# Performance work log

Hardware: AMD Instinct MI355X
Metric: run time of the kernel (lower is better)

Reference implementation:

```python
"""One layer of a hybrid decoder trunk with parallel head groups (Hymba-style), followed by the final RMSNorm.

Inputs:
  x   (BATCH, SEQ, D_MODEL) float32  residual stream
  mem (BATCH, MEM_LEN, D_MODEL) float32  fixed memory tokens
  plus learned parameters (see setup_inputs).
Output: (BATCH, SEQ, D_MODEL).

Per layer:
  1. x += W_out( concat[ norm(dilated-window attention heads), norm(short gated conv channels) ] ),
     with both head groups cut from ONE combined input projection of rmsnorm(x).
  2. x += 4-head cross-attention from rmsnorm(x) into rmsnorm(mem).
  3. x += squared-ReLU MLP(rmsnorm(x)).
Then a final RMSNorm.
"""
import math
import jax, jax.numpy as jnp
from jax import lax

D_MODEL = 1024
BATCH = 8
SEQ = 4096
DEPTH = 1

MEM_LEN = 256
ATT_WIDTH = D_MODEL // 2
HEAD_DIM = 64
N_ATT_HEADS = ATT_WIDTH // HEAD_DIM
CONV_WIDTH = D_MODEL - ATT_WIDTH
CONV_K = 3
DILATED_PATTERNS = ((128, 1), (512, 4), (2048, 16))
N_MEM_HEADS = 4
MEM_HEAD_DIM = D_MODEL // N_MEM_HEADS
D_FF = 4 * D_MODEL
NORM_EPS = 1e-6
NEG_INF = -1e30
IN_COLS = 3 * ATT_WIDTH + 3 * CONV_WIDTH


def rms_norm(x, g):
    xf = x.astype(jnp.float32)
    y = xf * lax.rsqrt(jnp.mean(xf * xf, axis=-1, keepdims=True) + NORM_EPS)
    return (y * g.astype(jnp.float32)).astype(x.dtype)


def dilated_window_attention(q, k, v, window, dilation):
    """Causal dilated sliding-window attention, NoPE.
    q, k, v: (B, S, H, E). Query t attends to keys t - j*dilation, j = 0..window//dilation.
    Keys are gathered by stride: positions are regrouped by residue mod dilation, giving
    subsequences on which the pattern is a plain causal band of window//dilation steps,
    evaluated as banded blocks (current block + previous block).
    Returns output (B, S, H, E) and log softmax denominator (B, S, H) in float32."""
    b, s, h, e = q.shape
    steps = window // dilation
    span = steps * dilation
    s_pad = -(-s // span) * span
    nb = s_pad // span
    pad = ((0, 0), (0, s_pad - s), (0, 0), (0, 0))

    def blocks(t):
        return jnp.pad(t, pad).reshape(b, nb, steps, dilation, h, e)

    def with_prev(t):
        prev = jnp.pad(t, ((0, 0), (1, 0), (0, 0), (0, 0), (0, 0), (0, 0)))[:, :-1]
        return jnp.concatenate([prev, t], axis=2)

    qb = blocks(q)
    kk = with_prev(blocks(k))
    vv = with_prev(blocks(v))
    scale = 1.0 / math.sqrt(e)
    scores = jnp.einsum('bnqrhe,bnkrhe->bnrhqk', qb, kk).astype(jnp.float32) * scale
    i = jnp.arange(steps)[:, None]
    j = jnp.arange(2 * steps)[None, :]
    band = (j >= i) & (j <= i + steps)
    has_prev = (jnp.arange(nb) > 0)[:, None, None]
    valid = band[None] & (has_prev | (j[None] >= steps))
    scores = jnp.where(valid[None, :, None, None], scores, NEG_INF)
    lse = jax.nn.logsumexp(scores, axis=-1)
    p = jnp.exp(scores - lse[..., None]).astype(v.dtype)
    o = jnp.einsum('bnrhqk,bnkrhe->bnqrhe', p, vv)
    o = o.reshape(b, s_pad, h, e)[:, :s]
    lse = jnp.transpose(lse, (0, 1, 4, 2, 3)).reshape(b, s_pad, h)[:, :s]
    return o, lse


def short_gated_conv(bg, cg, xc, conv_w):
    """y = B * causal_depthwise_conv3(C * x); inputs (B, S, CONV_WIDTH), conv_w (CONV_K, CONV_WIDTH)."""
    u = cg * xc
    up = jnp.pad(u, ((0, 0), (CONV_K - 1, 0), (0, 0)))
    s = u.shape[1]
    conv = sum(up[:, tap:tap + s] * conv_w[tap] for tap in range(CONV_K))
    return bg * conv


def hybrid_mixer(h, w_in, conv_w, g_attn_out, g_conv_out, w_out):
    b, s, _ = h.shape
    proj = h @ w_in
    q, k, v, bg, cg, xc = jnp.split(proj, 6, axis=-1)
    q = q.reshape(b, s, N_ATT_HEADS, HEAD_DIM)
    k = k.reshape(b, s, N_ATT_HEADS, HEAD_DIM)
    v = v.reshape(b, s, N_ATT_HEADS, HEAD_DIM)
    outs, lses = [], []
    for window, dilation in DILATED_PATTERNS:
        o, lse = dilated_window_attention(q, k, v, window, dilation)
        outs.append(o)
        lses.append(lse)
    mix_w = jax.nn.softmax(jnp.stack(lses, axis=0), axis=0)
    attn = jnp.einsum('pbsh,pbshe->bshe', mix_w, jnp.stack(outs, axis=0).astype(jnp.float32))
    attn = attn.astype(h.dtype).reshape(b, s, ATT_WIDTH)
    conv = short_gated_conv(bg, cg, xc, conv_w)
    merged = jnp.concatenate([rms_norm(attn, g_attn_out), rms_norm(conv, g_conv_out)], axis=-1)
    return merged @ w_out


def memory_cross_attention(h, mem_n, w_q_mem, w_kv_mem, w_o_mem):
    b, s, _ = h.shape
    q = (h @ w_q_mem).reshape(b, s, N_MEM_HEADS, MEM_HEAD_DIM)
    kv = mem_n @ w_kv_mem
    k, v = jnp.split(kv, 2, axis=-1)
    k = k.reshape(b, MEM_LEN, N_MEM_HEADS, MEM_HEAD_DIM)
    v = v.reshape(b, MEM_LEN, N_MEM_HEADS, MEM_HEAD_DIM)
    scores = jnp.einsum('bshe,bmhe->bhsm', q, k).astype(jnp.float32) / math.sqrt(MEM_HEAD_DIM)
    p = jax.nn.softmax(scores, axis=-1).astype(v.dtype)
    o = jnp.einsum('bhsm,bmhe->bshe', p, v).reshape(b, s, D_MODEL)
    return o @ w_o_mem


def squared_relu_mlp(h, w_up, w_down):
    a = jax.nn.relu(h @ w_up)
    return (a * a) @ w_down


def setup_inputs(seed: int = 0) -> dict:
    key = jax.random.key(seed)
    ks = jax.random.split(key, 17)
    f32 = jnp.float32

    def dense(k, fan_in, shape, gain=1.0):
        return jax.random.normal(k, shape, f32) * (gain * fan_in ** -0.5)

    def gain(k, n):
        return 1.0 + 0.02 * jax.random.normal(k, (n,), f32)

    return {
        "x": jax.random.normal(ks[0], (BATCH, SEQ, D_MODEL), f32),
        "mem": jax.random.normal(ks[1], (BATCH, MEM_LEN, D_MODEL), f32),
        "g_mix": gain(ks[2], D_MODEL),
        "w_in": dense(ks[3], D_MODEL, (D_MODEL, IN_COLS)),
        "conv_w": dense(ks[4], CONV_K, (CONV_K, CONV_WIDTH)),
        "g_attn_out": gain(ks[5], ATT_WIDTH),
        "g_conv_out": gain(ks[6], CONV_WIDTH),
        "w_out": dense(ks[7], D_MODEL, (D_MODEL, D_MODEL), 0.5),
        "g_xattn": gain(ks[8], D_MODEL),
        "g_mem": gain(ks[9], D_MODEL),
        "w_q_mem": dense(ks[10], D_MODEL, (D_MODEL, D_MODEL)),
        "w_kv_mem": dense(ks[11], D_MODEL, (D_MODEL, 2 * D_MODEL)),
        "w_o_mem": dense(ks[12], D_MODEL, (D_MODEL, D_MODEL), 0.5),
        "g_mlp": gain(ks[13], D_MODEL),
        "w_up": dense(ks[14], D_MODEL, (D_MODEL, D_FF)),
        "w_down": dense(ks[15], D_FF, (D_FF, D_MODEL), 0.5),
        "g_final": gain(ks[16], D_MODEL),
    }


def reference(x, mem, g_mix, w_in, conv_w, g_attn_out, g_conv_out, w_out,
              g_xattn, g_mem, w_q_mem, w_kv_mem, w_o_mem,
              g_mlp, w_up, w_down, g_final):
    for _ in range(DEPTH):
        x = x + hybrid_mixer(rms_norm(x, g_mix), w_in, conv_w, g_attn_out, g_conv_out, w_out)
        x = x + memory_cross_attention(rms_norm(x, g_xattn), rms_norm(mem, g_mem),
                                       w_q_mem, w_kv_mem, w_o_mem)
        x = x + squared_relu_mlp(rms_norm(x, g_mlp), w_up, w_down)
    return rms_norm(x, g_final)
```

## Files before the change

### kernel.hip

```cpp
#include <hip/hip_runtime.h>
#include <hip/hip_cooperative_groups.h>
#include <cstdio>
#include <cstdint>
namespace cg = cooperative_groups;

#ifndef N_LAUNCHES
#define N_LAUNCHES 1
#endif
#ifndef NAIVE_ATTN
#define NAIVE_ATTN 0
#endif

namespace pg8 {
#define PG8_LAS __attribute__((address_space(3)))
typedef unsigned short bf16_t;
typedef short bf16x8 __attribute__((ext_vector_type(8)));
typedef float f32x4 __attribute__((ext_vector_type(4)));
typedef unsigned u32x4 __attribute__((ext_vector_type(4)));
constexpr int BM = 256, BK = 64, HALF = 128, HTB = HALF * BK * 2  , STAGE_BYTES = 8 * HTB, NXCD = 8, WGM = 8;

__host__ __device__ __forceinline__ int lds_byte(int r, int c) { const int st = (r >> 4) * 2 + (c >> 5), rr = r & 15, cc = c & 31, ob = rr * 64 + cc * 2; return st * 1024 + (ob ^ (((ob >> 9) & 1) << 5)); }
__host__ __device__ __forceinline__ void stage_rc(int b, int& R, int& C) { const int st = b / 1024, sb = b % 1024, swz = sb ^ (((sb >> 9) & 1) << 5); R = (st >> 1) * 16 + swz / 64; C = (st & 1) * 32 + (swz % 64) / 2; }
__host__ __device__ __forceinline__ int perm32(int rho) { const int n = rho >> 4, i = rho & 15; return 8 * (i >> 2) + 4 * n + (i & 3); }

// ... 188 lines not shown
            PG8_WAIT_V(8); PG8_WAIT_L(0); PG8_BAR; PG8_MMA(1, 0, At, B0); PG8_MMA(1, 1, At, B1); PG8_BAR; PG8_SCHED;
            } else {
            PG8_LDB(B0, 0, 0); PG8_SCHED; PG8_LDA(At, 0, 0); PG8_STAGE(PG8_SA(1, 1), a1 + hstepA, voffA);
            PG8_WAIT_L(8); PG8_BAR; PG8_WAIT_L(0); PG8_MMA(0, 0, At, B0); PG8_BAR; PG8_SCHED;
            PG8_LDB(B1, 0, 1); PG8_STAGE(PG8_SB(0, 0), b2, voffB);
            PG8_BAR; PG8_WAIT_L(0); PG8_MMA(0, 1, At, B1); PG8_BAR;
            PG8_LDA(At, 0, 1); PG8_STAGE(PG8_SA(0, 0), a2, voffA);
            PG8_BAR; PG8_WAIT_L(0); PG8_MMA(1, 0, At, B0); PG8_BAR; PG8_SCHED;
            PG8_STAGE(PG8_SB(0, 1), b2 + hstepB, voffB);
            PG8_WAIT_V(6); PG8_BAR; PG8_MMA(1, 1, At, B1); PG8_BAR;
            PG8_LDB(B0, 1, 0); PG8_SCHED; PG8_LDA(At, 1, 0); PG8_STAGE(PG8_SA(0, 1), a2 + hstepA, voffA);
            PG8_WAIT_L(8); PG8_BAR; PG8_WAIT_L(0); PG8_MMA(0, 0, At, B0); PG8_BAR; PG8_SCHED;
            PG8_LDB(B1, 1, 1); PG8_STAGE(PG8_SB(1, 0), b3, voffB);
            PG8_BAR; PG8_WAIT_L(0); PG8_MMA(0, 1, At, B1); PG8_BAR;
            PG8_LDA(At, 1, 1); PG8_STAGE(PG8_SA(1, 0), a3, voffA);
            PG8_BAR; PG8_WAIT_L(0); PG8_MMA(1, 0, At, B0); PG8_BAR; PG8_SCHED;
            PG8_STAGE(PG8_SB(1, 1), b3 + hstepB, voffB);
            PG8_WAIT_V(6); PG8_BAR; PG8_MMA(1, 1, At, B1); PG8_BAR;
            }
        }
        if constexpr (ALIGN_EPI) { if (wr == 0) PG8_BAR; }
        if constexpr (!Epi::AFTER_DRAIN) { E(acc, cur, wr, wc, fr, fq); S.done(cur); }
        if (!has_next) break;
#pragma unroll
        for (int a = 0; a < 2; ++a)
#pragma unroll
            for (int b = 0; b < 2; ++b)
#pragma unroll
                for (int m = 0; m < 4; ++m)
#pragma unroll
                    for (int n = 0; n < 2; ++n) acc[a][b][m][n] = (f32x4){0.f, 0.f, 0.f, 0.f};
        cur = nxt; cA = nA; cB = nB; ++ui;
        if constexpr (ALIGN_EPI) { if (wr == 1) PG8_BAR; }
    }
    PG8_WAIT_V(0);
    if constexpr (!ALIGN_EPI) { if (wr == 0) PG8_BAR; }
    PG8_BAR;
    if constexpr (Epi::AFTER_DRAIN) { E.fused(acc, cur, wr, wc, fr, fq, lds, wid, lane); S.done(cur); }
#undef PG8_SA
#undef PG8_SB
#undef PG8_STAGE
#undef PG8_LDA
#undef PG8_LDB
#undef PG8_MMA
#undef PG8_WAIT_V
#undef PG8_WAIT_L
#undef PG8_BAR
#undef PG8_SCHED
}}

struct SchedStd {
    pg8::StaticOrder so; const char* A; const char* B; size_t tA, tB, bstride; int bshift;
    __device__ __forceinline__ void init(const void* A_, int lda, const void* B_, int ldb, int M, int N, int G, int c, int bshift_ = 30, size_t bstride_ = 0) {
        so.init(M, N, G, c); A = (const char*)A_; B = (const char*)B_; tA = (size_t)256 * lda * 2; tB = (size_t)256 * ldb * 2; bshift = bshift_; bstride = bstride_; }
    __device__ __forceinline__ bool next(int i, pg8::Unit& u) const { if (!so.next(i, u)) return false; u.a = A + (size_t)u.pm * tA; u.b = B + (size_t)u.pn * tB + (size_t)(u.pm >> bshift) * bstride; return true; }
    __device__ __forceinline__ void a_ready(const pg8::Unit&) const {}
    __device__ __forceinline__ void done(const pg8::Unit&) const {}
};
struct SchedMt {
    int G, c; const char* KV; const char* WqS;
    __device__ __forceinline__ bool next(int i, pg8::Unit& u) const { const int L = i * G + c; if (L >= 128) return false; const int b = L >> 4, h = (L >> 2) & 3, pn = L & 3;
        u.pm = b * 4 + h; u.pn = pn; u.a = KV + ((size_t)(b * 256) * 2048 + h * 256) * 2; u.b = WqS + ((size_t)pn * 256 * 1024 + h * 256) * 2; return true; }
    __device__ __forceinline__ void a_ready(const pg8::Unit&) const {}
    __device__ __forceinline__ void done(const pg8::Unit&) const {}
};
struct SchedNt {
    int G, c; const char* KV; const char* WoT;
    __device__ __forceinline__ bool next(int i, pg8::Unit& u) const { const int L = i * G + ((c + G / 2) % G); if (L >= 128) return false; const int b = L >> 4, pmc = (L >> 2) & 3, h = L & 3;
        u.pm = b * 4 + pmc; u.pn = h; u.a = WoT + ((size_t)pmc * 256 * 1024 + h * 256) * 2; u.b = KV + ((size_t)(b * 256) * 2048 + 1024 + h * 256) * 2; return true; }
    __device__ __forceinline__ void a_ready(const pg8::Unit&) const {}
    __device__ __forceinline__ void done(const pg8::Unit&) const {}
};

constexpr int NB = 8, SEQ = 4096, DM = 1024, MTOK = NB * SEQ, MEMLEN = 256, MMEM = NB * MEMLEN, INC = 3072, FF = 4096, AW = 512;
constexpr float EPS = 1e-6f, LOG2E = 1.4426950408889634f;
constexpr int NWAVES = 8;
constexpr size_t MiB = 1u << 20;
constexpr size_t WS_WIN = 1 * MiB, WS_WOUT = 7 * MiB, WS_WQS = 9 * MiB, WS_WKV = 11 * MiB, WS_WO = 15 * MiB, WS_WUP = 17 * MiB, WS_WDN = 25 * MiB;
constexpr size_t WS_MEMN = 33 * MiB, WS_KV = 37 * MiB, WS_MT = 45 * MiB, WS_NT = 61 * MiB, WS_SS1 = 77 * MiB, WS_SS2 = 79 * MiB;
constexpr size_t WS_H1 = 96 * MiB;
constexpr size_t WS_PROJ = 160 * MiB;
constexpr size_t WS_MRG = 352 * MiB;
constexpr size_t WS_HID = 96 * MiB;
constexpr size_t WS_END = 416 * MiB;
constexpr int RING_BYTES = 131072, XCH_OFF = RING_BYTES, LDS_BYTES = RING_BYTES + 8192 + 4096;

#define LAS __attribute__((address_space(3)))
typedef unsigned short bf16;
typedef float f32x4 __attribute__((ext_vector_type(4)));
typedef unsigned u32x4 __attribute__((ext_vector_type(4)));
typedef unsigned u32x2 __attribute__((ext_vector_type(2)));
#define LDS_WAIT() asm volatile("s_waitcnt lgkmcnt(0)" ::: "memory")
__device__ __forceinline__ unsigned f2bf(float f) { unsigned u = __builtin_bit_cast(unsigned, f); return (u + 0x7fffu + ((u >> 16) & 1u)) >> 16; }
__device__ __forceinline__ unsigned pk2(float lo, float hi) { return f2bf(lo) | (f2bf(hi) << 16); }
__device__ __forceinline__ float bf2f(unsigned v) { return __uint_as_float(v << 16); }
__device__ __forceinline__ float wave_sum(float v) {
#pragma unroll
    for (int o = 1; o < 64; o <<= 1) v += __shfl_xor(v, o);
    return v;
}

__device__ __forceinline__ void p0_transpose_item(const float* W, int K, int N, bf16* WT, const float* gain, LAS float* scr, int item, int lane) {
    const int nblk = N / 32, kb = item / nblk, nb = item % nblk, k0 = 64 * kb, n0 = 32 * nb;
#pragma unroll 8
    for (int i = 0; i < 32; ++i) { const int kk = 2 * i + (lane >> 5); const float g = gain ? gain[k0 + kk] : 1.0f; scr[kk * 33 + (lane & 31)] = W[(size_t)(k0 + kk) * N + n0 + (lane & 31)] * g; }
    LDS_WAIT(); asm volatile("" ::: "memory");
    const int c = lane & 7;
#pragma unroll
    for (int j = 0; j < 4; ++j) { const int n = (lane >> 3) + 8 * j; const LAS float* s = scr + (8 * c) * 33 + n;
        u32x4 o; o.x = pk2(s[0 * 33], s[1 * 33]); o.y = pk2(s[2 * 33], s[3 * 33]); o.z = pk2(s[4 * 33], s[5 * 33]); o.w = pk2(s[6 * 33], s[7 * 33]);
        *(u32x4*)(WT + (size_t)(n0 + n) * K + k0 + 8 * c) = o; }
    LDS_WAIT(); asm volatile("" ::: "memory");
}
__device__ __forceinline__ void rms_row_to_bf16(const float* xrow, const float* g, bf16* orow, int lane) {
    const f32x4* xr = (const f32x4*)xrow + lane; const f32x4* gr = (const f32x4*)g + lane;
    f32x4 v[4]; float s = 0.f;
#pragma unroll
    for (int j = 0; j < 4; ++j) { v[j] = xr[64 * j]; s += (v[j][0] * v[j][0] + v[j][1] * v[j][1]) + (v[j][2] * v[j][2] + v[j][3] * v[j][3]); }
    const float rs = 1.0f / sqrtf(wave_sum(s) * (1.0f / 1024.0f) + EPS);
    u32x2* o8 = (u32x2*)orow + lane;
#pragma unroll
    for (int j = 0; j < 4; ++j) { const f32x4 gv = gr[64 * j]; u32x2 o; o.x = pk2(v[j][0] * rs * gv[0], v[j][1] * rs * gv[1]); o.y = pk2(v[j][2] * rs * gv[2], v[j][3] * rs * gv[3]); o8[64 * j] = o; }
}

struct Args { const float* in[17]; float* out; unsigned char* ws; int ph_lo, ph_hi; };
enum { I_X = 0, I_MEM, I_GMIX, I_WIN, I_CONVW, I_GATT, I_GCONV, I_WOUT, I_GX, I_GMEM, I_WQ, I_WKV, I_WO, I_GMLP, I_WUP, I_WDN, I_GFIN };

__device__ __forceinline__ void p0_prologue(const Args& a, LAS unsigned char* lds, int gw, int NGW, int wave, int lane) {
    unsigned char* ws = a.ws;
    LAS float* scr = (LAS float*)(lds + wave * 16384);
    constexpr int I_IN = 16 * 96, I_OUT = 16 * 32, I_KV = 16 * 64, I_O = 16 * 32, I_UP = 16 * 128, I_DN = 64 * 32;
    constexpr int NITEMS = I_IN + I_OUT + I_KV + I_O + I_UP + I_DN;
    for (int it = gw; it < NITEMS; it += NGW) {
        int r = it;
        if (r < I_IN) { p0_transpose_item(a.in[I_WIN], 1024, 3072, (bf16*)(ws + WS_WIN), nullptr, scr, r, lane); continue; } r -= I_IN;
        if (r < I_OUT) { p0_transpose_item(a.in[I_WOUT], 1024, 1024, (bf16*)(ws + WS_WOUT), nullptr, scr, r, lane); continue; } r -= I_OUT;
        if (r < I_KV) { p0_transpose_item(a.in[I_WKV], 1024, 2048, (bf16*)(ws + WS_WKV), nullptr, scr, r, lane); continue; } r -= I_KV;
        if (r < I_O) { p0_transpose_item(a.in[I_WO], 1024, 1024, (bf16*)(ws + WS_WO), nullptr, scr, r, lane); continue; } r -= I_O;
        if (r < I_UP) { p0_transpose_item(a.in[I_WUP], 1024, 4096, (bf16*)(ws + WS_WUP), a.in[I_GMLP], scr, r, lane); continue; } r -= I_UP;
        p0_transpose_item(a.in[I_WDN], 4096, 1024, (bf16*)(ws + WS_WDN), nullptr, scr, r, lane);
    }
    for (int c = gw; c < 1024; c += NGW) { const float g = a.in[I_GX][c]; const f32x4* wr_ = (const f32x4*)(a.in[I_WQ] + (size_t)c * 1024) + lane; u32x2* o8 = (u32x2*)((bf16*)(ws + WS_WQS) + (size_t)c * 1024) + lane;
#pragma unroll
        for (int j = 0; j < 4; ++j) { const f32x4 v = wr_[64 * j]; u32x2 o; o.x = pk2(v[0] * g, v[1] * g); o.y = pk2(v[2] * g, v[3] * g); o8[64 * j] = o; } }
    for (int m = gw; m < MMEM; m += NGW) rms_row_to_bf16(a.in[I_MEM] + (size_t)m * 1024, a.in[I_GMEM], (bf16*)(ws + WS_MEMN) + (size_t)m * 1024, lane);
    for (int m = gw; m < MTOK; m += NGW) rms_row_to_bf16(a.in[I_X] + (size_t)m * 1024, a.in[I_GMIX], (bf16*)(ws + WS_H1) + (size_t)m * 1024, lane);
}

__device__ __forceinline__ void unpack8(const u32x4 w, float (&f)[8]) {
#pragma unroll
    for (int i = 0; i < 4; ++i) { f[2 * i] = __uint_as_float(w[i] << 16); f[2 * i + 1] = __uint_as_float(w[i] & 0xffff0000u); }
}
__device__ __forceinline__ void conv_part(const bf16* proj, const float* conv_w, const float* g_c, bf16* merged, int token, int lane) {
    const int t = token & (SEQ - 1); const bf16* prow = proj + (size_t)token * INC; const int c0 = 8 * lane;
    float bg[8], cg0[8], xc0[8], cg1[8], xc1[8], cg2[8], xc2[8];
    unpack8(*(const u32x4*)(prow + 1536 + c0), bg); unpack8(*(const u32x4*)(prow + 2048 + c0), cg0); unpack8(*(const u32x4*)(prow + 2560 + c0), xc0);
    const u32x4 z = {0u, 0u, 0u, 0u};
    unpack8(t >= 1 ? *(const u32x4*)(prow - INC + 2048 + c0) : z, cg1); unpack8(t >= 1 ? *(const u32x4*)(prow - INC + 2560 + c0) : z, xc1);
    unpack8(t >= 2 ? *(const u32x4*)(prow - 2 * INC + 2048 + c0) : z, cg2); unpack8(t >= 2 ? *(const u32x4*)(prow - 2 * INC + 2560 + c0) : z, xc2);
    float y[8]; float ss = 0.f;
#pragma unroll
    for (int e = 0; e < 8; ++e) { const float w0 = conv_w[c0 + e], w1 = conv_w[512 + c0 + e], w2 = conv_w[1024 + c0 + e];
        y[e] = bg[e] * (w0 * (cg2[e] * xc2[e]) + w1 * (cg1[e] * xc1[e]) + w2 * (cg0[e] * xc0[e])); ss += y[e] * y[e]; }
    const float rs = 1.0f / sqrtf(wave_sum(ss) * (1.0f / 512.0f) + EPS);
    u32x4 o;
#pragma unroll
    for (int i = 0; i < 4; ++i) o[i] = pk2(y[2 * i] * rs * g_c[c0 + 2 * i], y[2 * i + 1] * rs * g_c[c0 + 2 * i + 1]);
// ... 53 lines not shown
#pragma unroll
          for (int d0 = 0; d0 < 4; ++d0) qf[d0] = *(const bf16x8*)(qrow + d0 * 16); }
        f32x16 o0 = {0.f}, o1 = {0.f};
#pragma unroll
        for (int i = 0; i < 16; ++i) { o0[i] = 0.f; o1[i] = 0.f; }
        float m_run = -1.0e20f, l = 0.f;
#pragma unroll 1
        for (int p = 0; p < 3; ++p) {
            const int dsh = 4 - 2 * p, dil = 1 << dsh, qs = 1 << (2 * p), ntile = (p == 0) ? 5 : (p == 1) ? 8 : 20;
            const int emin = -(base_t >> dsh);
            const int ehi = qs * r32, elo = max(ehi - 128, emin);
            const unsigned rng = (unsigned)(ehi - elo);
            int c = max(0, (emin + 128) >> 5);
            bf16x8 kf[4]; u32x4 vv[4];
#define P2_LOAD(cc) do { const int e0_ = -128 + 32 * (cc); \
                { int tk = base_t + (e0_ + r32) * dil; tk = min(max(tk, 0), SEQ - 1); const bf16* kp = pb + (size_t)tk * INC + 512 + h * 64 + hi * 8; \
                  _Pragma("unroll") for (int d0 = 0; d0 < 4; ++d0) kf[d0] = *(const bf16x8*)(kp + d0 * 16); } \
                _Pragma("unroll") for (int j = 0; j < 4; ++j) { int tv = base_t + (e0_ + (lane >> 3) + 8 * j) * dil; tv = min(max(tv, 0), SEQ - 1); \
                  vv[j] = *(const u32x4*)(pb + (size_t)tv * INC + 1024 + h * 64 + (lane & 7) * 8); } } while (0)
            P2_LOAD(c);
#pragma unroll 1
            for (; c < ntile; ++c) {
                bf16x8 kc[4]; u32x4 vc[4];
#pragma unroll
                for (int j = 0; j < 4; ++j) { kc[j] = kf[j]; vc[j] = vv[j]; }
                if (c + 1 < ntile) P2_LOAD(c + 1);
                f32x16 pt;
#pragma unroll
                for (int i = 0; i < 16; ++i) pt[i] = 0.f;
#pragma unroll
                for (int d0 = 0; d0 < 4; ++d0) pt = __builtin_amdgcn_mfma_f32_32x32x16_bf16(kc[d0], qf[d0], pt, 0, 0, 0);
                const int x = -128 + 32 * c - elo + 4 * hi;
                float mx = -1.0e30f;
#pragma unroll
                for (int i = 0; i < 16; ++i) { const unsigned y = (unsigned)(x + (i & 3) + 8 * (i >> 2)); pt[i] = (y <= rng) ? pt[i] : -1.0e30f; mx = fmaxf(mx, pt[i]); }
                mx = swap32_max(mx);
                const float mn = fmaxf(m_run, mx), f = exp2f(m_run - mn); m_run = mn;
                float rsum = 0.f;
#pragma unroll
                for (int i = 0; i < 16; ++i) { pt[i] = exp2f(pt[i] - mn); rsum += pt[i]; }
                l = l * f + rsum;
#pragma unroll
                for (int i = 0; i < 16; ++i) { o0[i] *= f; o1[i] *= f; }
#pragma unroll
                for (int j = 0; j < 4; ++j) *(LAS u32x4*)(vbuf + vw_off + j * 512) = vc[j];
                const bf16x8 pf0 = packp(pt, 0), pf1 = packp(pt, 8);
#pragma unroll
                for (int ks = 0; ks < 2; ++ks) {
                    const s16x4 a0 = vtr(vbuf + vr_off + ks * 1024), a1 = vtr(vbuf + vr_off + ks * 1024 + 512);
                    const s16x4 b0 = vtr(vbuf + vr_off + 2048 + ks * 1024), b1 = vtr(vbuf + vr_off + 2048 + ks * 1024 + 512);
                    const bf16x8 v0 = {a0[0], a0[1], a0[2], a0[3], a1[0], a1[1], a1[2], a1[3]}, v1 = {b0[0], b0[1], b0[2], b0[3], b1[0], b1[1], b1[2], b1[3]};
                    o0 = __builtin_amdgcn_mfma_f32_32x32x16_bf16(v0, ks ? pf1 : pf0, o0, 0, 0, 0);
                    o1 = __builtin_amdgcn_mfma_f32_32x32x16_bf16(v1, ks ? pf1 : pf0, o1, 0, 0, 0);
                }
            }
#undef P2_LOAD
        }
        l = swap32_sum(l);
        const float inv = 1.0f / l;
        float ss = 0.f;
#pragma unroll
        for (int i = 0; i < 16; ++i) { o0[i] *= inv; o1[i] *= inv; ss += o0[i] * o0[i] + o1[i] * o1[i]; }
        ss = swap32_sum(ss);
        LAS float* sq = ssq + (it & 1) * 256;
        if (hi == 0) sq[h * 32 + r32] = ss;
        __syncthreads();
        float tot = 0.f;
#pragma unroll
        for (int hh = 0; hh < 8; ++hh) tot += sq[hh * 32 + r32];
        const float rs = 1.0f / sqrtf(tot * (1.0f / 512.0f) + EPS);
        const size_t token = (size_t)b * SEQ + base_t + 16 * r32;
        bf16* mrow = merged + token * 1024 + h * 64 + 4 * hi;
        const float* gp = g_a + h * 64 + 4 * hi;
#pragma unroll
        for (int g4 = 0; g4 < 4; ++g4) {
            const f32x4 ga = *(const f32x4*)(gp + 8 * g4), gb = *(const f32x4*)(gp + 32 + 8 * g4);
            u32x2 wa, wb;
            wa.x = pg8::cvt_pk_bf16(o0[4 * g4] * rs * ga[0], o0[4 * g4 + 1] * rs * ga[1]); wa.y = pg8::cvt_pk_bf16(o0[4 * g4 + 2] * rs * ga[2], o0[4 * g4 + 3] * rs * ga[3]);
            wb.x = pg8::cvt_pk_bf16(o1[4 * g4] * rs * gb[0], o1[4 * g4 + 1] * rs * gb[1]); wb.y = pg8::cvt_pk_bf16(o1[4 * g4 + 2] * rs * gb[2], o1[4 * g4 + 3] * rs * gb[3]);
            *(u32x2*)(mrow + 8 * g4) = wa; *(u32x2*)(mrow + 32 + 8 * g4) = wb;
        }
#pragma unroll 1
        for (int k = 0; k < 4; ++k) conv_part(proj, conv_w, g_c, merged, (int)((size_t)b * SEQ + base_t + 16 * (wave * 4 + k)), lane);
    }
}
__device__ __forceinline__ void p8_final(float* out, const float* g, int gw, int NGW, int lane) {
    for (int m = gw; m < MTOK; m += NGW) {
        f32x4* xr = (f32x4*)(out + (size_t)m * 1024) + lane; const f32x4* gr = (const f32x4*)g + lane;
        f32x4 v[4]; float s = 0.f;
#pragma unroll
        for (int j = 0; j < 4; ++j) { v[j] = xr[64 * j]; s += (v[j][0] * v[j][0] + v[j][1] * v[j][1]) + (v[j][2] * v[j][2] + v[j][3] * v[j][3]); }
        const float rs = 1.0f / sqrtf(wave_sum(s) * (1.0f / 1024.0f) + EPS);
#pragma unroll
        for (int j = 0; j < 4; ++j) xr[64 * j] = v[j] * rs * gr[64 * j];
    }
}

#define RLX_AGENT __ATOMIC_RELAXED, __HIP_MEMORY_SCOPE_AGENT
#define XB_TMO      128
#define XB_XCNT(j)  (256  + 64 * (j))
#define XB_XSUB(j)  (1280 + 64 * (j))
#define XB_XGEN(j)  (2304 + 64 * (j))
#define XB_TOP      3328
#define XB_TOPGEN   3392
#define XCD_BAR_WORDS 3456
#define XB_SPIN_CAP (1u << 18)

__device__ __forceinline__ unsigned xb_ld(unsigned* p)              { return __hip_atomic_load(p, __ATOMIC_RELAXED, __HIP_MEMORY_SCOPE_AGENT); }
__device__ __forceinline__ unsigned xb_add(unsigned* p, unsigned v) { return __hip_atomic_fetch_add(p, v, __ATOMIC_RELAXED, __HIP_MEMORY_SCOPE_AGENT); }
__device__ __forceinline__ unsigned xb_xcc_id() { return (unsigned)__builtin_amdgcn_s_getreg((3 << 11) | 20) & 0xFu; }
#define XB_SPIN(cond, bar) do { unsigned _sp = 0; while (cond) { __builtin_amdgcn_s_sleep(1); \
    if ((++_sp & 255u) == 0u) { if (xb_ld(&(bar)[XB_TMO])) break; if (_sp > XB_SPIN_CAP) { atomicAdd(&(bar)[XB_TMO], 1u); break; } } } } while (0)

struct XcdBarrier {
    unsigned* bar; unsigned x;
    volatile LAS unsigned* st;
};

__device__ __forceinline__ XcdBarrier xcd_barrier_post(unsigned* bar, volatile LAS unsigned* st) {
    XcdBarrier b; b.bar = bar; b.x = xb_xcc_id(); b.st = st;
    if (threadIdx.x == 0) (void)xb_add(&bar[XB_XCNT(b.x)], 1u);
    return b;
}
__device__ __forceinline__ void xcd_barrier_complete(unsigned* bar, unsigned x, unsigned& nloc, unsigned& nx) {
    const unsigned G = gridDim.x * gridDim.y * gridDim.z;
    unsigned sum, cnt, mine, sp = 0u;
    for (;;) {
        sum = 0u; cnt = 0u; mine = 0u;
#pragma unroll
        for (unsigned j = 0; j < 16; ++j) { const unsigned c = xb_ld(&bar[XB_XCNT(j)]); sum += c; cnt += (c > 0u) ? 1u : 0u; mine = (j == x) ? c : mine; }
        if (sum == G) break;
        __builtin_amdgcn_s_sleep(1);
        if ((++sp & 255u) == 0u) { if (xb_ld(&bar[XB_TMO])) break; if (sp > XB_SPIN_CAP) { atomicAdd(&bar[XB_TMO], 1u); break; } }
    }
    nloc = mine > 0u ? mine : 1u; nx = cnt > 0u ? cnt : 1u;
}

__device__ __forceinline__ void xcd_barrier(const XcdBarrier& b) {
    asm volatile("s_waitcnt vmcnt(0)" ::: "memory");
    __syncthreads();
    if (threadIdx.x == 0) {
        unsigned* bar = b.bar;
        __builtin_amdgcn_s_waitcnt(0);
        unsigned nloc = b.st[0], nx = b.st[1];
        if (nloc == 0u) { xcd_barrier_complete(bar, b.x, nloc, nx); b.st[0] = nloc; b.st[1] = nx; }
        const unsigned old = xb_add(&bar[XB_XSUB(b.x)], 1u);
        const unsigned gen = old / nloc;
        if (old + 1u == (gen + 1u) * nloc) {
            __builtin_amdgcn_fence(__ATOMIC_RELEASE, "agent");
            asm volatile("s_waitcnt vmcnt(0)" ::: "memory");
            const unsigned og = xb_add(&bar[XB_TOP], 1u);
            const unsigned tg = og / nx;
            if (og + 1u == (tg + 1u) * nx) xb_add(&bar[XB_TOPGEN], 1u);
            else XB_SPIN(xb_ld(&bar[XB_TOPGEN]) == tg, bar);
            __builtin_amdgcn_fence(__ATOMIC_ACQUIRE, "agent");
            xb_add(&bar[XB_XGEN(b.x)], 1u);
            asm volatile("s_waitcnt vmcnt(0)" ::: "memory");
        } else {
            XB_SPIN(xb_ld(&bar[XB_XGEN(b.x)]) == gen, bar);
            __builtin_amdgcn_fence(__ATOMIC_ACQUIRE, "agent");
            asm volatile("s_waitcnt vmcnt(0)" ::: "memory");
        }
    }
    __syncthreads();
}
constexpr int NPHASE = 9;
#ifndef DUP_PHASE
#define DUP_PHASE -1
#endif
#define NREP(k) ((k) == DUP_PHASE ? 2 : 1)
__global__ void __launch_bounds__(NWAVES * 64, 2) mega(Args a) {
    extern __shared__ __attribute__((aligned(16))) unsigned char lds_raw[];
    LAS unsigned char* lds = (LAS unsigned char*)lds_raw;
    const int wave = __builtin_amdgcn_readfirstlane((int)threadIdx.x >> 6);
#define LANE() ({ int t_ = threadIdx.x; asm volatile("" : "+v"(t_)); t_ & 63; })
    const int G = gridDim.x, bx = blockIdx.x;
    const int gw = bx * NWAVES + wave, NGW = G * NWAVES;
    unsigned char* ws = a.ws;
    const int lo = a.ph_lo, hi = a.ph_hi;
    if (lo < 0) cg::this_grid().sync();
    volatile LAS unsigned* MISC = (volatile LAS unsigned*)(lds + XCH_OFF + 8192);
    if (threadIdx.x < 64) MISC[threadIdx.x] = 0u;
    __syncthreads();
    XcdBarrier bar; bar.bar = (unsigned*)ws; bar.x = 0; bar.st = nullptr;
    if (hi - lo > 1) bar = xcd_barrier_post((unsigned*)ws, MISC + 8);
#define IN(k) (lo <= (k) && (k) < hi)
#define SEAM(k) do { if (IN(k) && IN((k) + 1)) xcd_barrier(bar); } while (0)
    bf16* const H1 = (bf16*)(ws + WS_H1); bf16* const PROJ = (bf16*)(ws + WS_PROJ); bf16* const MRG = (bf16*)(ws + WS_MRG); bf16* const HID = (bf16*)(ws + WS_HID);
    bf16* const KV = (bf16*)(ws + WS_KV); bf16* const MT = (bf16*)(ws + WS_MT); bf16* const NT = (bf16*)(ws + WS_NT);
    float* const SS1 = (float*)(ws + WS_SS1); float* const SS2 = (float*)(ws + WS_SS2);

    if (IN(0)) for (int rep = 0; rep < NREP(0); ++rep) { p0_prologue(a, lds, gw, NGW, wave, LANE()); __syncthreads(); }
    SEAM(0);
    if (IN(1)) for (int rep = 0; rep < NREP(1); ++rep) {
        { pg8::Gemm g{1024, 1024, 1024}; SchedStd S; S.init(H1, 1024, ws + WS_WIN, 1024, MTOK, INC, G, bx); pg8::EpiStore E{PROJ, INC, 2, 0.125f * LOG2E};
          pg8::gemm_phase<pg8::EpiStore, SchedStd, true, true>(lds, g, S, E); }
        { pg8::Gemm g{1024, 1024, 1024}; SchedStd S; S.init(ws + WS_MEMN, 1024, ws + WS_WKV, 1024, MMEM, 2048, G, bx); pg8::EpiStore E{KV, 2048, 0, 1.0f};
          pg8::gemm_phase<pg8::EpiStore, SchedStd, true, true>(lds, g, S, E); }
    }
    SEAM(1);
    if (IN(2)) for (int rep = 0; rep < NREP(2); ++rep) {
        int k256 = 256; asm volatile("" : "+s"(k256));
        { pg8::Gemm g{k256, 2048, 1024}; SchedMt S{G, bx, (const char*)KV, (const char*)(ws + WS_WQS)}; pg8::EpiStore E{MT, 1024, 0, 1.0f};
          pg8::gemm_phase<pg8::EpiStore, SchedMt, true, true>(lds, g, S, E); }
        { pg8::Gemm g{k256, 1024, 2048}; SchedNt S{G, bx, (const char*)KV, (const char*)(ws + WS_WO)}; pg8::EpiStore E{NT, 1024, 0, 1.0f};
          pg8::gemm_phase<pg8::EpiStore, SchedNt, true, true>(lds, g, S, E); }
#if NAIVE_ATTN
        p2_naive(PROJ, a.in[I_CONVW], a.in[I_GATT], a.in[I_GCONV], MRG, gw, NGW, LANE());
#else
        __syncthreads();
        p2_attn(PROJ, a.in[I_CONVW], a.in[I_GATT], a.in[I_GCONV], MRG, lds, G, bx, wave, LANE());
#endif
    }
    SEAM(2);
    if (IN(3)) for (int rep = 0; rep < NREP(3); ++rep) { pg8::Gemm g{1024, 1024, 1024}; SchedStd S; S.init(MRG, 1024, ws + WS_WOUT, 1024, MTOK, 1024, G, bx); pg8::EpiResid<false> E{a.in[I_X], nullptr, H1, SS1};
        pg8::gemm_phase<pg8::EpiResid<false>, SchedStd, true, true>(lds, g, S, E); }
    SEAM(3);
    if (IN(4)) for (int rep = 0; rep < NREP(4); ++rep) { pg8::Gemm g{1024, 1024, 1024}; SchedStd S; S.init(H1, 1024, MT, 1024, MTOK, 1024, G, bx, 4, (size_t)1024 * 1024 * 2); pg8::EpiSoftmax E{SS1, PROJ, (LAS float*)(lds + XCH_OFF)};
        pg8::gemm_phase<pg8::EpiSoftmax, SchedStd, true, true>(lds, g, S, E); }
    SEAM(4);
    if (IN(5)) { pg8::Gemm g{1024, 1024, 1024}; SchedStd S; S.init(PROJ, 1024, NT, 1024, MTOK, 1024, G, bx, 4, (size_t)1024 * 1024 * 2); pg8::EpiResid<true> E{H1, nullptr, MRG, SS2};
        pg8::gemm_phase<pg8::EpiResid<true>, SchedStd, true, true>(lds, g, S, E); }
    SEAM(5);
    if (IN(6)) for (int rep = 0; rep < NREP(6); ++rep) { pg8::Gemm g{1024, 1024, 1024}; SchedStd S; S.init(MRG, 1024, ws + WS_WUP, 1024, MTOK, FF, G, bx); pg8::EpiRelu2 E{SS2, HID};
        pg8::gemm_phase<pg8::EpiRelu2, SchedStd, true, true>(lds, g, S, E); }
    SEAM(6);
    if (IN(7)) { pg8::Gemm g{4096, 4096, 4096}; SchedStd S; S.init(HID, 4096, ws + WS_WDN, 4096, MTOK, 1024, G, bx); pg8::EpiResid<true> E{MRG, a.out, nullptr, nullptr};
        pg8::gemm_phase<pg8::EpiResid<true>, SchedStd, true, true>(lds, g, S, E); }
    SEAM(7);
    if (IN(8)) p8_final(a.out, a.in[I_GFIN], gw, NGW, LANE());
#undef IN
#undef SEAM
}

extern "C" void kernel_launch(void* const* d_in, const int* in_sizes, int n_in, void* d_out, int out_size, void* d_ws, size_t ws_size, hipStream_t stream) {
    static int grid = 0;
    if (grid == 0) {
        if (n_in != 17 || in_sizes[0] != MTOK * DM || out_size != MTOK * DM || ws_size < WS_END) { fprintf(stderr, "kernel_launch: unexpected shapes (n_in %d, in0 %d, out %d, ws %zu); nothing launched\n", n_in, n_in > 0 ? in_sizes[0] : -1, out_size, ws_size); grid = -1; return; }
        int dev = 0, cus = 0, per_cu = 0;
        if (hipGetDevice(&dev) != hipSuccess || hipDeviceGetAttribute(&cus, hipDeviceAttributeMultiprocessorCount, dev) != hipSuccess) { grid = -1; return; }
        if (hipFuncSetAttribute((const void*)mega, hipFuncAttributeMaxDynamicSharedMemorySize, LDS_BYTES) != hipSuccess) { fprintf(stderr, "kernel_launch: hipFuncSetAttribute failed\n"); grid = -1; return; }
        if (hipOccupancyMaxActiveBlocksPerMultiprocessor(&per_cu, (const void*)mega, NWAVES * 64, LDS_BYTES) != hipSuccess || per_cu < 1) { fprintf(stderr, "kernel_launch: occupancy query says %d\n", per_cu); per_cu = 1; }
        (void)hipGetLastError();
        grid = cus * per_cu;
    }
    if (grid < 0) return;
    Args a{};
    for (int i = 0; i < 17; ++i) a.in[i] = (const float*)d_in[i];
    a.out = (float*)d_out; a.ws = (unsigned char*)d_ws;
#if N_LAUNCHES == 1
    if (hipMemsetAsync(d_ws, 0, 16384, stream) != hipSuccess) { fprintf(stderr, "kernel_launch: hipMemsetAsync failed\n"); return; }
    a.ph_lo = 0; a.ph_hi = NPHASE;
    void* args[] = {&a};
    hipError_t e = hipLaunchCooperativeKernel((const void*)mega, dim3(grid), dim3(NWAVES * 64), args, LDS_BYTES, stream);
    if (e != hipSuccess) fprintf(stderr, "kernel_launch: cooperative launch failed: %s (grid %d)\n", hipGetErrorString(e), grid);
#else
    for (int li = 0; li < NPHASE; ++li) { a.ph_lo = li; a.ph_hi = li + 1; hipLaunchKernelGGL(mega, dim3(grid), dim3(NWAVES * 64), LDS_BYTES, stream, a); }
#endif
}
```

Measured before the change: 1.360 ms.

## Split dilated attention into per-pattern units with LSE-merge phase and register prefetch

Replaces the fused attention+norm+conv phase with a new attention phase that treats each (batch, dilation pattern, head, residue, chunk) as an independent unit. Each unit writes an unnormalized partial output and its log-sum-exp to workspace, and prefetches the next unit's Q/K/V into registers while the current one computes. A new merge phase then combines the three patterns by LSE weighting, applies the RMSNorm gain, and runs the conv part. The goal is finer-grained, better-balanced work across blocks and overlap of global loads with compute. In exchange it adds an extra grid barrier and extra global writes and reads of the partial outputs and LSE values.

```diff
diff --git a/kernel.hip b/kernel.hip
--- a/kernel.hip
+++ b/kernel.hip
@@ -294,7 +294,10 @@
 constexpr size_t WS_PROJ = 160 * MiB;
 constexpr size_t WS_MRG = 352 * MiB;
 constexpr size_t WS_HID = 96 * MiB;
-constexpr size_t WS_END = 416 * MiB;
+constexpr size_t WS_LSE = 82 * MiB;
+constexpr size_t WS_OP01 = 96 * MiB;
+constexpr size_t WS_OP2 = 416 * MiB;
+constexpr size_t WS_END = 448 * MiB;
 constexpr int RING_BYTES = 131072, XCH_OFF = RING_BYTES, LDS_BYTES = RING_BYTES + 8192 + 4096;
 
 #define LAS __attribute__((address_space(3)))
@@ -514,6 +517,116 @@
         }
 #pragma unroll 1
         for (int k = 0; k < 4; ++k) conv_part(proj, conv_w, g_c, merged, (int)((size_t)b * SEQ + base_t + 16 * (wave * 4 + k)), lane);
+    }
+}
+
+constexpr int P2_UNITS = 3072, P2_KIMG = 0, P2_VIMG = 49152;
+struct P2Unit { const bf16* pb; int h, p, dil, r, m0; size_t tokbase; };
+__device__ __forceinline__ P2Unit p2_decode(int L, const bf16* proj) {
+    P2Unit u; const int xcd = L & 7, idx = L >> 3, b = idx / 48, rem = idx % 48, uu = rem & 15; u.p = rem >> 4; u.h = xcd;
+    const int dsh = 2 * u.p; u.dil = 1 << dsh; const int chunk = uu & ((16 >> dsh) - 1); u.r = uu >> (4 - dsh); u.m0 = chunk * 256;
+    u.pb = proj + (size_t)b * SEQ * INC; u.tokbase = (size_t)b * SEQ; return u;
+}
+__device__ __forceinline__ void p2a_attn(const bf16* proj, bf16* op01, bf16* op2, float* lse, LAS unsigned char* lds, int G, int bx, int wave, int tid) {
+    const int lane = tid & 63, r32 = lane & 31, hi = lane >> 5;
+    const int vr_off = (4 * hi + ((lane & 15) >> 2)) * 64 + ((lane >> 4) & 1) * 32 + (lane & 3) * 8;
+    u32x4 kreg[6], vreg[6]; bf16x8 qn[4];
+#define P2A_ISSUE(LL) do { const P2Unit un = p2_decode((LL), proj); \
+        { const bf16* qrow = un.pb + (size_t)((un.m0 + 32 * wave + r32) * un.dil + un.r) * INC + un.h * 64 + hi * 8; \
+          _Pragma("unroll") for (int d0 = 0; d0 < 4; ++d0) qn[d0] = *(const bf16x8*)(qrow + d0 * 16); } \
+        _Pragma("unroll") for (int j = 0; j < 6; ++j) { const int q = tid + 512 * j, row = q >> 3, ch = q & 7; const int pos = max(un.m0 - 128 + row, 0); \
+          const bf16* kp = un.pb + (size_t)(pos * un.dil + un.r) * INC + 512 + un.h * 64 + ch * 8; kreg[j] = *(const u32x4*)kp; vreg[j] = *(const u32x4*)(kp + 512); } } while (0)
+    int L = bx;
+    if (L < P2_UNITS) P2A_ISSUE(L);
+#pragma unroll 1
+    for (; L < P2_UNITS; L += G) {
+        const P2Unit u = p2_decode(L, proj);
+        __syncthreads();
+#pragma unroll
+        for (int j = 0; j < 6; ++j) { const int q = tid + 512 * j, row = q >> 3, ch = q & 7;
+            *(LAS u32x4*)(lds + P2_KIMG + row * 128 + ((ch ^ (row & 7)) * 16)) = kreg[j];
+            *(LAS u32x4*)(lds + P2_VIMG + (row >> 5) * 4096 + (ch >> 2) * 2048 + (row & 31) * 64 + (ch & 3) * 16) = vreg[j]; }
+        bf16x8 qf[4];
+#pragma unroll
+        for (int d0 = 0; d0 < 4; ++d0) qf[d0] = qn[d0];
+        __syncthreads();
+        if (L + G < P2_UNITS) P2A_ISSUE(L + G);
+        f32x16 o0, o1;
+#pragma unroll
+        for (int i = 0; i < 16; ++i) { o0[i] = 0.f; o1[i] = 0.f; }
+        float m_run = -1.0e20f, l = 0.f;
+#pragma unroll
+        for (int j = 0; j < 5; ++j) {
+            const int kt = wave + j;
+            if (u.m0 - 128 + 32 * kt >= 0) {
+                const LAS unsigned char* kb = lds + P2_KIMG + kt * 4096 + r32 * 128;
+                f32x16 pt;
+#pragma unroll
+                for (int i = 0; i < 16; ++i) pt[i] = 0.f;
+#pragma unroll
+                for (int d0 = 0; d0 < 4; ++d0) { const bf16x8 kf = *(const LAS bf16x8*)(kb + (((2 * d0 + hi) ^ (r32 & 7)) * 16)); pt = __builtin_amdgcn_mfma_f32_32x32x16_bf16(kf, qf[d0], pt, 0, 0, 0); }
+                if (j == 0) {
+#pragma unroll
+                    for (int i = 0; i < 16; ++i) { const int kk = (i & 3) + 8 * (i >> 2) + 4 * hi; pt[i] = (kk >= r32) ? pt[i] : -1.0e30f; } }
+                if (j == 4) {
+#pragma unroll
+                    for (int i = 0; i < 16; ++i) { const int kk = (i & 3) + 8 * (i >> 2) + 4 * hi; pt[i] = (kk <= r32) ? pt[i] : -1.0e30f; } }
+                float mx = pt[0];
+#pragma unroll
+                for (int i = 1; i < 16; ++i) mx = fmaxf(mx, pt[i]);
+                mx = swap32_max(mx);
+                const float mn = fmaxf(m_run, mx), f = __builtin_amdgcn_exp2f(m_run - mn); m_run = mn;
+                float rsum = 0.f;
+#pragma unroll
+                for (int i = 0; i < 16; ++i) { pt[i] = __builtin_amdgcn_exp2f(pt[i] - mn); rsum += pt[i]; }
+                l = l * f + rsum;
+#pragma unroll
+                for (int i = 0; i < 16; ++i) { o0[i] *= f; o1[i] *= f; }
+                const bf16x8 pf0 = packp(pt, 0), pf1 = packp(pt, 8);
+                const LAS unsigned char* vb = lds + P2_VIMG + kt * 4096 + vr_off;
+#pragma unroll
+                for (int ks = 0; ks < 2; ++ks) {
+                    const s16x4 a0 = vtr(vb + ks * 1024), a1 = vtr(vb + ks * 1024 + 512), b0 = vtr(vb + 2048 + ks * 1024), b1 = vtr(vb + 2048 + ks * 1024 + 512);
+                    const bf16x8 v0 = {a0[0], a0[1], a0[2], a0[3], a1[0], a1[1], a1[2], a1[3]}, v1 = {b0[0], b0[1], b0[2], b0[3], b1[0], b1[1], b1[2], b1[3]};
+                    o0 = __builtin_amdgcn_mfma_f32_32x32x16_bf16(v0, ks ? pf1 : pf0, o0, 0, 0, 0);
+                    o1 = __builtin_amdgcn_mfma_f32_32x32x16_bf16(v1, ks ? pf1 : pf0, o1, 0, 0, 0);
+                }
+            }
+        }
+        l = swap32_sum(l);
+        const float inv = 1.0f / l;
+        const size_t token = u.tokbase + (size_t)(u.m0 + 32 * wave + r32) * u.dil + u.r;
+        bf16* orow = (u.p == 2 ? op2 : op01 + (size_t)u.p * MTOK * AW) + token * AW + u.h * 64 + 4 * hi;
+#pragma unroll
+        for (int g4 = 0; g4 < 4; ++g4) {
+            u32x2 wa, wb;
+            wa.x = pg8::cvt_pk_bf16(o0[4 * g4] * inv, o0[4 * g4 + 1] * inv); wa.y = pg8::cvt_pk_bf16(o0[4 * g4 + 2] * inv, o0[4 * g4 + 3] * inv);
+            wb.x = pg8::cvt_pk_bf16(o1[4 * g4] * inv, o1[4 * g4 + 1] * inv); wb.y = pg8::cvt_pk_bf16(o1[4 * g4 + 2] * inv, o1[4 * g4 + 3] * inv);
+            *(u32x2*)(orow + 8 * g4) = wa; *(u32x2*)(orow + 32 + 8 * g4) = wb;
+        }
+        if (hi == 0) lse[((size_t)u.p * MTOK + token) * 8 + u.h] = m_run + __builtin_amdgcn_logf(l);
+    }
+#undef P2A_ISSUE
+}
+__device__ __forceinline__ void p3_merge(const bf16* proj, const bf16* op01, const bf16* op2, const float* lse, const float* conv_w, const float* g_a, const float* g_c, bf16* merged, int gw, int NGW, int lane) {
+#pragma unroll 1
+    for (int token = gw; token < MTOK; token += NGW) {
+        const int hh = lane >> 3, c0 = 8 * lane;
+        const float l0 = lse[(size_t)token * 8 + hh], l1 = lse[((size_t)MTOK + token) * 8 + hh], l2 = lse[((size_t)2 * MTOK + token) * 8 + hh];
+        const float mx = fmaxf(l0, fmaxf(l1, l2));
+        float w0 = __builtin_amdgcn_exp2f(l0 - mx), w1 = __builtin_amdgcn_exp2f(l1 - mx), w2 = __builtin_amdgcn_exp2f(l2 - mx);
+        const float winv = 1.0f / (w0 + w1 + w2); w0 *= winv; w1 *= winv; w2 *= winv;
+        float a0[8], a1[8], a2[8];
+        unpack8(*(const u32x4*)(op01 + (size_t)token * AW + c0), a0); unpack8(*(const u32x4*)(op01 + ((size_t)MTOK + token) * AW + c0), a1); unpack8(*(const u32x4*)(op2 + (size_t)token * AW + c0), a2);
+        float y[8]; float ss = 0.f;
+#pragma unroll
+        for (int e = 0; e < 8; ++e) { y[e] = w0 * a0[e] + w1 * a1[e] + w2 * a2[e]; ss += y[e] * y[e]; }
+        const float rs = 1.0f / sqrtf(wave_sum(ss) * (1.0f / 512.0f) + EPS);
+        u32x4 o;
+#pragma unroll
+        for (int i = 0; i < 4; ++i) o[i] = pk2(y[2 * i] * rs * g_a[c0 + 2 * i], y[2 * i + 1] * rs * g_a[c0 + 2 * i + 1]);
+        *(u32x4*)(merged + (size_t)token * 1024 + c0) = o;
+        conv_part(proj, conv_w, g_c, merged, token, lane);
     }
 }
 __device__ __forceinline__ void p8_final(float* out, const float* g, int gw, int NGW, int lane) {
@@ -596,7 +709,7 @@
     }
     __syncthreads();
 }
-constexpr int NPHASE = 9;
+constexpr int NPHASE = 10;
 #ifndef DUP_PHASE
 #define DUP_PHASE -1
 #endif
@@ -622,16 +735,18 @@
     bf16* const KV = (bf16*)(ws + WS_KV); bf16* const MT = (bf16*)(ws + WS_MT); bf16* const NT = (bf16*)(ws + WS_NT);
     float* const SS1 = (float*)(ws + WS_SS1); float* const SS2 = (float*)(ws + WS_SS2);
 
-    if (IN(0)) for (int rep = 0; rep < NREP(0); ++rep) { p0_prologue(a, lds, gw, NGW, wave, LANE()); __syncthreads(); }
-    SEAM(0);
-    if (IN(1)) for (int rep = 0; rep < NREP(1); ++rep) {
+    enum { PH_PRO = 0, PH_PROJ, PH_ATTN, PH_MERGE, PH_WOUT, PH_S, PH_PN, PH_UP, PH_DOWN, PH_FINAL };
+    bf16* const OP01 = (bf16*)(ws + WS_OP01); bf16* const OP2 = (bf16*)(ws + WS_OP2); float* const LSE = (float*)(ws + WS_LSE);
+    if (IN(PH_PRO)) for (int rep = 0; rep < NREP(PH_PRO); ++rep) { p0_prologue(a, lds, gw, NGW, wave, LANE()); __syncthreads(); }
+    SEAM(PH_PRO);
+    if (IN(PH_PROJ)) for (int rep = 0; rep < NREP(PH_PROJ); ++rep) {
         { pg8::Gemm g{1024, 1024, 1024}; SchedStd S; S.init(H1, 1024, ws + WS_WIN, 1024, MTOK, INC, G, bx); pg8::EpiStore E{PROJ, INC, 2, 0.125f * LOG2E};
           pg8::gemm_phase<pg8::EpiStore, SchedStd, true, true>(lds, g, S, E); }
         { pg8::Gemm g{1024, 1024, 1024}; SchedStd S; S.init(ws + WS_MEMN, 1024, ws + WS_WKV, 1024, MMEM, 2048, G, bx); pg8::EpiStore E{KV, 2048, 0, 1.0f};
           pg8::gemm_phase<pg8::EpiStore, SchedStd, true, true>(lds, g, S, E); }
     }
-    SEAM(1);
-    if (IN(2)) for (int rep = 0; rep < NREP(2); ++rep) {
+    SEAM(PH_PROJ);
+    if (IN(PH_ATTN)) for (int rep = 0; rep < NREP(PH_ATTN); ++rep) {
         int k256 = 256; asm volatile("" : "+s"(k256));
         { pg8::Gemm g{k256, 2048, 1024}; SchedMt S{G, bx, (const char*)KV, (const char*)(ws + WS_WQS)}; pg8::EpiStore E{MT, 1024, 0, 1.0f};
           pg8::gemm_phase<pg8::EpiStore, SchedMt, true, true>(lds, g, S, E); }
@@ -640,27 +755,30 @@
 #if NAIVE_ATTN
         p2_naive(PROJ, a.in[I_CONVW], a.in[I_GATT], a.in[I_GCONV], MRG, gw, NGW, LANE());
 #else
-        __syncthreads();
-        p2_attn(PROJ, a.in[I_CONVW], a.in[I_GATT], a.in[I_GCONV], MRG, lds, G, bx, wave, LANE());
+        { int t_ = threadIdx.x; asm volatile("" : "+v"(t_)); p2a_attn(PROJ, OP01, OP2, LSE, lds, G, bx, wave, t_); }
 #endif
     }
-    SEAM(2);
-    if (IN(3)) for (int rep = 0; rep < NREP(3); ++rep) { pg8::Gemm g{1024, 1024, 1024}; SchedStd S; S.init(MRG, 1024, ws + WS_WOUT, 1024, MTOK, 1024, G, bx); pg8::EpiResid<false> E{a.in[I_X], nullptr, H1, SS1};
+    SEAM(PH_ATTN);
+#if !NAIVE_ATTN
+    if (IN(PH_MERGE)) for (int rep = 0; rep < NREP(PH_MERGE); ++rep) p3_merge(PROJ, OP01, OP2, LSE, a.in[I_CONVW], a.in[I_GATT], a.in[I_GCONV], MRG, gw, NGW, LANE());
+#endif
+    SEAM(PH_MERGE);
+    if (IN(PH_WOUT)) for (int rep = 0; rep < NREP(PH_WOUT); ++rep) { pg8::Gemm g{1024, 1024, 1024}; SchedStd S; S.init(MRG, 1024, ws + WS_WOUT, 1024, MTOK, 1024, G, bx); pg8::EpiResid<false> E{a.in[I_X], nullptr, H1, SS1};
         pg8::gemm_phase<pg8::EpiResid<false>, SchedStd, true, true>(lds, g, S, E); }
-    SEAM(3);
-    if (IN(4)) for (int rep = 0; rep < NREP(4); ++rep) { pg8::Gemm g{1024, 1024, 1024}; SchedStd S; S.init(H1, 1024, MT, 1024, MTOK, 1024, G, bx, 4, (size_t)1024 * 1024 * 2); pg8::EpiSoftmax E{SS1, PROJ, (LAS float*)(lds + XCH_OFF)};
+    SEAM(PH_WOUT);
+    if (IN(PH_S)) for (int rep = 0; rep < NREP(PH_S); ++rep) { pg8::Gemm g{1024, 1024, 1024}; SchedStd S; S.init(H1, 1024, MT, 1024, MTOK, 1024, G, bx, 4, (size_t)1024 * 1024 * 2); pg8::EpiSoftmax E{SS1, PROJ, (LAS float*)(lds + XCH_OFF)};
         pg8::gemm_phase<pg8::EpiSoftmax, SchedStd, true, true>(lds, g, S, E); }
-    SEAM(4);
-    if (IN(5)) { pg8::Gemm g{1024, 1024, 1024}; SchedStd S; S.init(PROJ, 1024, NT, 1024, MTOK, 1024, G, bx, 4, (size_t)1024 * 1024 * 2); pg8::EpiResid<true> E{H1, nullptr, MRG, SS2};
+    SEAM(PH_S);
+    if (IN(PH_PN)) { pg8::Gemm g{1024, 1024, 1024}; SchedStd S; S.init(PROJ, 1024, NT, 1024, MTOK, 1024, G, bx, 4, (size_t)1024 * 1024 * 2); pg8::EpiResid<true> E{H1, nullptr, MRG, SS2};
         pg8::gemm_phase<pg8::EpiResid<true>, SchedStd, true, true>(lds, g, S, E); }
-    SEAM(5);
-    if (IN(6)) for (int rep = 0; rep < NREP(6); ++rep) { pg8::Gemm g{1024, 1024, 1024}; SchedStd S; S.init(MRG, 1024, ws + WS_WUP, 1024, MTOK, FF, G, bx); pg8::EpiRelu2 E{SS2, HID};
+    SEAM(PH_PN);
+    if (IN(PH_UP)) for (int rep = 0; rep < NREP(PH_UP); ++rep) { pg8::Gemm g{1024, 1024, 1024}; SchedStd S; S.init(MRG, 1024, ws + WS_WUP, 1024, MTOK, FF, G, bx); pg8::EpiRelu2 E{SS2, HID};
         pg8::gemm_phase<pg8::EpiRelu2, SchedStd, true, true>(lds, g, S, E); }
-    SEAM(6);
-    if (IN(7)) { pg8::Gemm g{4096, 4096, 4096}; SchedStd S; S.init(HID, 4096, ws + WS_WDN, 4096, MTOK, 1024, G, bx); pg8::EpiResid<true> E{MRG, a.out, nullptr, nullptr};
+    SEAM(PH_UP);
+    if (IN(PH_DOWN)) { pg8::Gemm g{4096, 4096, 4096}; SchedStd S; S.init(HID, 4096, ws + WS_WDN, 4096, MTOK, 1024, G, bx); pg8::EpiResid<true> E{MRG, a.out, nullptr, nullptr};
         pg8::gemm_phase<pg8::EpiResid<true>, SchedStd, true, true>(lds, g, S, E); }
-    SEAM(7);
-    if (IN(8)) p8_final(a.out, a.in[I_GFIN], gw, NGW, LANE());
+    SEAM(PH_DOWN);
+    if (IN(PH_FINAL)) p8_final(a.out, a.in[I_GFIN], gw, NGW, LANE());
 #undef IN
 #undef SEAM
 }
```

New measurement: 1.259 ms. 1.08x faster.
